# Kernel tuning notes

Measured on AMD Instinct MI355X. Metric: run time of the kernel, lower is better.

## Reference

```python
"""Hybrid decoder trunk: DEPTH layers, each
  x = x + 1/2 * SwiGLU_1(RMSNorm(x))                       (macaron half-step FFN)
  x = x + W_out [ SSD | SWA-GQA+sinks+T5 bias | chunked SGU ] (RMSNorm(x) W_in)
  x = x + 1/2 * SwiGLU_2(RMSNorm(x))                       (macaron half-step FFN)
followed by a final RMSNorm.  All token mixers are causal.
Input  x: (BATCH, SEQ, D_MODEL) float32.  Output: (BATCH, SEQ, D_MODEL).
"""
import math
import jax, jax.numpy as jnp
from jax import lax
import numpy as np

D_MODEL = 1024
BATCH = 8
SEQ = 4096
DEPTH = 2

D_MIX = D_MODEL
SSD_HEADS = 8
SSD_HEAD_DIM = 64
SSD_INNER = SSD_HEADS * SSD_HEAD_DIM
SSD_GROUPS = 2
SSD_STATE = 128
SSD_CONV = 4
SSD_CHUNK = 128
SSD_XBC = SSD_INNER + 2 * SSD_GROUPS * SSD_STATE
ATT_Q_HEADS = 4
ATT_KV_HEADS = 2
ATT_HEAD_DIM = 64
ATT_WIDTH = ATT_Q_HEADS * ATT_HEAD_DIM
ATT_KV_WIDTH = ATT_KV_HEADS * ATT_HEAD_DIM
WINDOW = 128
REL_BUCKETS = 32
REL_MAX_DIST = 128
GM_GROUPS = 4
GM_GROUP_DIM = 64
GM_WIDTH = GM_GROUPS * GM_GROUP_DIM
GM_CHUNK = 128
D_FF = 2816
EPS = 1e-6

OFF_Z = 0
OFF_XBC = OFF_Z + SSD_INNER
OFF_DT = OFF_XBC + SSD_XBC
OFF_Q = OFF_DT + SSD_HEADS
OFF_K = OFF_Q + ATT_WIDTH
OFF_V = OFF_K + ATT_KV_WIDTH
OFF_U = OFF_V + ATT_KV_WIDTH
OFF_GV = OFF_U + GM_WIDTH
D_IN_PROJ = OFF_GV + GM_WIDTH


def rmsnorm(x, w):
    xf = x.astype(jnp.float32)
    y = xf * lax.rsqrt(jnp.mean(xf * xf, axis=-1, keepdims=True) + EPS)
    return (y * w.astype(jnp.float32)).astype(x.dtype)


def layernorm(x, w, b):
    xf = x.astype(jnp.float32)
    mu = jnp.mean(xf, axis=-1, keepdims=True)
    xc = xf - mu
    y = xc * lax.rsqrt(jnp.mean(xc * xc, axis=-1, keepdims=True) + EPS)
    return (y * w.astype(jnp.float32) + b.astype(jnp.float32)).astype(x.dtype)


def swiglu(x, w_gate, w_up, w_down):
    return (jax.nn.silu(x @ w_gate) * (x @ w_up)) @ w_down


def causal_depthwise_conv(x, w, b):
    c = x.shape[-1]
    y = lax.conv_general_dilated(
        x, w.astype(x.dtype)[:, None, :], window_strides=(1,),
        padding=[(SSD_CONV - 1, 0)], dimension_numbers=("NWC", "WIO", "NWC"),
        feature_group_count=c)
    return y + b.astype(x.dtype)


def ssd_mixer(z, xbc_raw, dt_raw, conv_w, conv_b, dt_bias, a_log, d_skip, norm_w):
    """Mamba-2 SSD. z: (B,S,512), xbc_raw: (B,S,1024), dt_raw: (B,S,8)."""
    bsz, s, _ = z.shape
    L, G, N, P = SSD_CHUNK, SSD_GROUPS, SSD_STATE, SSD_HEAD_DIM
    hpg = SSD_HEADS // G
    nc = s // L
    xbc = jax.nn.silu(causal_depthwise_conv(xbc_raw, conv_w, conv_b))
    x = xbc[..., :SSD_INNER].reshape(bsz, nc, L, G, hpg, P)
    bm = xbc[..., SSD_INNER:SSD_INNER + G * N].reshape(bsz, nc, L, G, N)
    cm = xbc[..., SSD_INNER + G * N:].reshape(bsz, nc, L, G, N)
    dt = jax.nn.softplus(dt_raw.astype(jnp.float32) + dt_bias.astype(jnp.float32))
    dt = dt.reshape(bsz, nc, L, G, hpg)
    a = dt * (-jnp.exp(a_log.astype(jnp.float32))).reshape(G, hpg)
    a_cs = jnp.cumsum(a, axis=2)
    xdt = x * dt[..., None].astype(x.dtype)
    causal = jnp.tril(jnp.ones((L, L), dtype=bool))[None, None, :, :, None, None]
    seg = a_cs[:, :, :, None] - a_cs[:, :, None]
    decay = jnp.exp(jnp.where(causal, seg, -jnp.inf)).astype(x.dtype)
    cb = jnp.einsum('bclgn,bcsgn->bclsg', cm, bm)
    y_diag = jnp.einsum('bclsgh,bcsghp->bclghp', cb[..., None] * decay, xdt)
    decay_end = jnp.exp(a_cs[:, :, -1:] - a_cs).astype(x.dtype)
    states = jnp.einsum('bclgn,bclghp->bcghpn', bm, xdt * decay_end[..., None])
    chunk_decay = jnp.exp(a_cs[:, :, -1])

    def step(carry, inp):
        st, dec = inp
        return carry * dec[..., None, None] + st, carry

    init = jnp.zeros((bsz, G, hpg, P, N), jnp.float32)
    _, prev = lax.scan(step, init, (jnp.swapaxes(states.astype(jnp.float32), 0, 1),
                                    jnp.swapaxes(chunk_decay, 0, 1)))
    prev = jnp.swapaxes(prev, 0, 1).astype(x.dtype)
    y_off = jnp.einsum('bclgn,bcghpn->bclghp', cm, prev) * jnp.exp(a_cs)[..., None].astype(x.dtype)
    y = y_diag + y_off + x * d_skip.astype(x.dtype).reshape(G, hpg)[:, :, None]
    y = y.reshape(bsz, s, SSD_INNER)
    return rmsnorm(y * jax.nn.silu(z), norm_w)


def rel_bucket_band():
    """Static T5 causal bucket ids and validity for a (WINDOW, 2*WINDOW) band."""
    W = WINDOW
    dist = np.arange(W)[:, None] - np.arange(2 * W)[None, :] + W
    n = np.maximum(dist, 0)
    max_exact = REL_BUCKETS // 2
    large = max_exact + (np.log(np.maximum(n, 1) / max_exact) / np.log(REL_MAX_DIST / max_exact)
                         * (REL_BUCKETS - max_exact)).astype(np.int32)
    large = np.minimum(large, REL_BUCKETS - 1)
    bucket = np.where(n < max_exact, n, large).astype(np.int32)
    valid = (dist >= 0) & (dist < W)
    return bucket, valid


def swa_attention(q, k, v, sinks, rel_table):
    """Sliding-window GQA with per-head sinks and T5 relative bias, banded blocks.
    q: (B,S,256), k/v: (B,S,128), sinks: (4,), rel_table: (32,4)."""
    bsz, s, _ = q.shape
    W, KV, Dh = WINDOW, ATT_KV_HEADS, ATT_HEAD_DIM
    G = ATT_Q_HEADS // KV
    nb = s // W
    q = q.reshape(bsz, nb, W, KV, G, Dh)
    k = k.reshape(bsz, nb, W, KV, Dh)
    v = v.reshape(bsz, nb, W, KV, Dh)
    pad = ((0, 0), (1, 0), (0, 0), (0, 0), (0, 0))
    kk = jnp.concatenate([jnp.pad(k, pad)[:, :-1], k], axis=2)
    vv = jnp.concatenate([jnp.pad(v, pad)[:, :-1], v], axis=2)
    scores = jnp.einsum('bnqhgd,bnkhd->bnhgqk', q, kk).astype(jnp.float32) / math.sqrt(Dh)
    bucket, valid = rel_bucket_band()
    bias = rel_table.astype(jnp.float32)[bucket]
    bias = jnp.transpose(bias, (2, 0, 1)).reshape(KV, G, W, 2 * W)
    first_ok = np.arange(2 * W) >= W
    mask = jnp.asarray(valid)[None] & ((jnp.arange(nb) > 0)[:, None, None] | jnp.asarray(first_ok)[None, None])
    scores = jnp.where(mask[None, :, None, None], scores + bias, -jnp.inf)
    sink = sinks.astype(jnp.float32).reshape(KV, G)[None, None, :, :, None, None]
    m = jnp.maximum(jnp.max(scores, axis=-1, keepdims=True), sink)
    p = jnp.exp(scores - m)
    p = p / (jnp.sum(p, axis=-1, keepdims=True) + jnp.exp(sink - m))
    out = jnp.einsum('bnhgqk,bnkhd->bnqhgd', p.astype(vv.dtype), vv)
    return out.reshape(bsz, s, ATT_WIDTH)


def chunk_sgu(u, gv, ln_w, ln_b, w_s, b_s):
    """Causal chunked spatial gating: u * (tril(W_s) v + b) within 128-position chunks.
    u, gv: (B,S,256); w_s: (4,128,128); b_s: (4,128)."""
    bsz, s, _ = u.shape
    C = GM_CHUNK
    nc = s // C
    u = jax.nn.gelu(u)
    gv = layernorm(jax.nn.gelu(gv), ln_w, ln_b).reshape(bsz, nc, C, GM_GROUPS, GM_GROUP_DIM)
    w = w_s * jnp.tril(jnp.ones((C, C), dtype=w_s.dtype))[None]
    mixed = jnp.einsum('gts,bcsgd->bctgd', w, gv) + jnp.transpose(b_s)[None, None, :, :, None]
    return u * mixed.reshape(bsz, s, GM_WIDTH)


def setup_inputs(seed: int = 0) -> dict:
    key = jax.random.key(seed)
    ks = jax.random.split(key, 32)

    def nrm(k, shape, scale):
        return jax.random.normal(k, shape, jnp.float32) * scale

    def gain(k, shape):
        return 1.0 + 0.02 * jax.random.normal(k, shape, jnp.float32)

    dt = jnp.exp(jax.random.uniform(ks[10], (DEPTH, SSD_HEADS), jnp.float32)
                 * (math.log(0.1) - math.log(0.001)) + math.log(0.001))
    return {
        "x": jax.random.normal(ks[0], (BATCH, SEQ, D_MODEL), jnp.float32),
        "ffn1_norm": gain(ks[1], (DEPTH, D_MODEL)),
        "ffn1_w_gate": nrm(ks[2], (DEPTH, D_MODEL, D_FF), D_MODEL ** -0.5),
        "ffn1_w_up": nrm(ks[3], (DEPTH, D_MODEL, D_FF), D_MODEL ** -0.5),
        "ffn1_w_down": nrm(ks[4], (DEPTH, D_FF, D_MODEL), D_FF ** -0.5),
        "mix_norm": gain(ks[5], (DEPTH, D_MODEL)),
        "w_in": nrm(ks[6], (DEPTH, D_MODEL, D_IN_PROJ), D_MODEL ** -0.5),
        "conv_w": nrm(ks[7], (DEPTH, SSD_CONV, SSD_XBC), SSD_CONV ** -0.5),
        "conv_b": nrm(ks[8], (DEPTH, SSD_XBC), 0.02),
        "dt_bias": dt + jnp.log(-jnp.expm1(-dt)),
        "a_log": jnp.log(jax.random.uniform(ks[11], (DEPTH, SSD_HEADS), jnp.float32, 1.0, 16.0)),
        "d_skip": gain(ks[12], (DEPTH, SSD_HEADS)),
        "ssd_norm": gain(ks[13], (DEPTH, SSD_INNER)),
        "attn_sinks": nrm(ks[14], (DEPTH, ATT_Q_HEADS), 0.5),
        "rel_bias": nrm(ks[15], (REL_BUCKETS, ATT_Q_HEADS), 0.5),
        "attn_out_norm": gain(ks[16], (DEPTH, ATT_WIDTH)),
        "sgu_ln_w": gain(ks[17], (DEPTH, GM_WIDTH)),
        "sgu_ln_b": nrm(ks[18], (DEPTH, GM_WIDTH), 0.02),
        "sgu_w": nrm(ks[19], (DEPTH, GM_GROUPS, GM_CHUNK, GM_CHUNK), GM_CHUNK ** -0.5),
        "sgu_b": 1.0 + nrm(ks[20], (DEPTH, GM_GROUPS, GM_CHUNK), 0.1),
        "sgu_out_norm": gain(ks[21], (DEPTH, GM_WIDTH)),
        "w_out": nrm(ks[22], (DEPTH, D_MIX, D_MODEL), D_MIX ** -0.5),
        "ffn2_norm": gain(ks[23], (DEPTH, D_MODEL)),
        "ffn2_w_gate": nrm(ks[24], (DEPTH, D_MODEL, D_FF), D_MODEL ** -0.5),
        "ffn2_w_up": nrm(ks[25], (DEPTH, D_MODEL, D_FF), D_MODEL ** -0.5),
        "ffn2_w_down": nrm(ks[26], (DEPTH, D_FF, D_MODEL), D_FF ** -0.5),
        "final_norm": gain(ks[27], (D_MODEL,)),
    }


def reference(x, ffn1_norm, ffn1_w_gate, ffn1_w_up, ffn1_w_down, mix_norm, w_in,
              conv_w, conv_b, dt_bias, a_log, d_skip, ssd_norm, attn_sinks, rel_bias,
              attn_out_norm, sgu_ln_w, sgu_ln_b, sgu_w, sgu_b, sgu_out_norm, w_out,
              ffn2_norm, ffn2_w_gate, ffn2_w_up, ffn2_w_down, final_norm):
    for l in range(DEPTH):
        x = x + 0.5 * swiglu(rmsnorm(x, ffn1_norm[l]), ffn1_w_gate[l], ffn1_w_up[l], ffn1_w_down[l])
        h = rmsnorm(x, mix_norm[l])
        proj = h @ w_in[l]
        y_ssd = ssd_mixer(proj[..., OFF_Z:OFF_XBC], proj[..., OFF_XBC:OFF_DT],
                          proj[..., OFF_DT:OFF_Q], conv_w[l], conv_b[l], dt_bias[l],
                          a_log[l], d_skip[l], ssd_norm[l])
        y_att = rmsnorm(swa_attention(proj[..., OFF_Q:OFF_K], proj[..., OFF_K:OFF_V],
                                      proj[..., OFF_V:OFF_U], attn_sinks[l], rel_bias),
                        attn_out_norm[l])
        y_sgu = rmsnorm(chunk_sgu(proj[..., OFF_U:OFF_GV], proj[..., OFF_GV:],
                                  sgu_ln_w[l], sgu_ln_b[l], sgu_w[l], sgu_b[l]),
                        sgu_out_norm[l])
        x = x + jnp.concatenate([y_ssd, y_att, y_sgu], axis=-1) @ w_out[l]
        x = x + 0.5 * swiglu(rmsnorm(x, ffn2_norm[l]), ffn2_w_gate[l], ffn2_w_up[l], ffn2_w_down[l])
    return rmsnorm(x, final_norm)
```

## Files before the change

### kernel.hip

```cpp
#include <hip/hip_runtime.h>
#include <hip/hip_cooperative_groups.h>
#include <cstdio>
#include <cstdint>
namespace cg = cooperative_groups;
namespace pg8 {
#define PG8_LAS __attribute__((address_space(3)))
typedef unsigned short bf16_t;
typedef short bf16x8 __attribute__((ext_vector_type(8)));
typedef float f32x4 __attribute__((ext_vector_type(4)));
typedef unsigned u32x4 __attribute__((ext_vector_type(4)));
constexpr int BM = 256, BK = 64, HALF = 128, HTB = HALF * BK * 2  , STAGE_BYTES = 8 * HTB, NXCD = 8, WGM = 8;

__host__ __device__ __forceinline__ int lds_byte(int r, int c) { const int st = (r >> 4) * 2 + (c >> 5), rr = r & 15, cc = c & 31, ob = rr * 64 + cc * 2; return st * 1024 + (ob ^ (((ob >> 9) & 1) << 5)); }
__host__ __device__ __forceinline__ void stage_rc(int b, int& R, int& C) { const int st = b / 1024, sb = b % 1024, swz = sb ^ (((sb >> 9) & 1) << 5); R = (st >> 1) * 16 + swz / 64; C = (st & 1) * 32 + (swz % 64) / 2; }
__host__ __device__ __forceinline__ int perm32(int rho) { const int n = rho >> 4, i = rho & 15; return 8 * (i >> 2) + 4 * n + (i & 3); }

struct Unit { int pm, pn; };
struct Gemm { const bf16_t* A; const bf16_t* Bt; int M, N, K; };

struct StaticOrder {
    int nM, nN, nwg, G, c;
    __host__ __device__ void init(int M, int N, int G_, int c_) { nM = M / BM; nN = N / BM; nwg = nM * nN; G = G_; c = c_; }
    __host__ __device__ bool next(int i, Unit& u) const {
        const long L = (long)i * G + c; if (L >= nwg) return false;
// ... 120 lines not shown
#undef PG8_STAGE
#undef PG8_LDA
#undef PG8_LDB
#undef PG8_MMA
#undef PG8_WAIT_V
#undef PG8_WAIT_L
#undef PG8_BAR
#undef PG8_SCHED
}
}

#define LAS __attribute__((address_space(3)))
#define DI __device__ __forceinline__
typedef unsigned short bf16;
typedef short bf16x8 __attribute__((ext_vector_type(8)));
typedef float f32x4 __attribute__((ext_vector_type(4)));
typedef unsigned u32x4 __attribute__((ext_vector_type(4)));
typedef unsigned u32x2 __attribute__((ext_vector_type(2)));

constexpr int BATCH = 8, SEQ = 4096, DM = 1024, MTOK = BATCH * SEQ, DFF = 2816, DEPTH = 2;
constexpr int NGU = 2 * DFF;
constexpr int NPROJ = 2816;
constexpr int DINP = 2568;
constexpr int PC_Z = 0, PC_XBC = 512, PC_Q = 1536, PC_K = 1792, PC_V = 1920, PC_U = 2048, PC_GV = 2304, PC_DT = 2560;
constexpr int NCH = 32;
constexpr float EPS = 1e-6f;
constexpr size_t MiB = 1u << 20;
constexpr size_t WS_BAR = 65536, WS_CD = 0, WS_SSQ = 89 * MiB, WS_MSSQ = 3 * MiB, WS_DTRAW = 5 * MiB, WS_SGUW = 6 * MiB, WS_W = 8 * MiB;
constexpr size_t WL_GU1 = 0, WL_D1 = 11 * MiB, WL_IN = WL_D1 + 5632 * 1024, WL_OUT = WL_IN + 5632 * 1024, WL_GU2 = WL_OUT + 2 * MiB, WL_D2 = WL_GU2 + 11 * MiB, WL_SIZE = WL_D2 + 5632 * 1024;
constexpr size_t WS_XB = 96 * MiB, WS_ST = 96 * MiB, WS_ACT = 160 * MiB, WS_YG = 160 * MiB, WS_YCAT = 224 * MiB, WS_PV = 288 * MiB, WS_PROJ = 336 * MiB, WS_END = 512 * MiB;
static_assert(WS_W + 2 * WL_SIZE <= WS_XB, "weights fit");
constexpr int LDS_BYTES = 147456;
#ifndef PH
#define PH 2047
#endif

__device__ const unsigned char T5_BUCKET[128] = {0,1,2,3,4,5,6,7,8,9,10,11,12,13,14,15,16,16,16,17,17,18,18,18,19,19,19,20,20,20,20,21,21,21,21,22,22,22,22,22,23,23,23,23,23,23,24,24,24,24,24,24,25,25,25,25,25,25,25,26,26,26,26,26,26,26,26,27,27,27,27,27,27,27,27,27,27,28,28,28,28,28,28,28,28,28,28,29,29,29,29,29,29,29,29,29,29,29,29,30,30,30,30,30,30,30,30,30,30,30,30,30,30,31,31,31,31,31,31,31,31,31,31,31,31,31,31,31};

DI float bf2f(unsigned short b) { return __uint_as_float((unsigned)b << 16); }
typedef float f32x2_t __attribute__((ext_vector_type(2)));
typedef __bf16 bf16x2_t __attribute__((ext_vector_type(2)));
DI unsigned pk2(float lo, float hi) { const f32x2_t v = {lo, hi}; const bf16x2_t b = __builtin_convertvector(v, bf16x2_t); return __builtin_bit_cast(unsigned, b); }
DI unsigned short f2bf(float f) { return (unsigned short)(pk2(f, 0.f) & 0xffffu); }
DI void unpack8(u32x4 r, float (&v)[8]) {
    v[0] = __uint_as_float(r.x << 16); v[1] = __uint_as_float(r.x & 0xffff0000u); v[2] = __uint_as_float(r.y << 16); v[3] = __uint_as_float(r.y & 0xffff0000u);
    v[4] = __uint_as_float(r.z << 16); v[5] = __uint_as_float(r.z & 0xffff0000u); v[6] = __uint_as_float(r.w << 16); v[7] = __uint_as_float(r.w & 0xffff0000u);
}
DI u32x4 pack8(const float (&v)[8]) { u32x4 r; r.x = pk2(v[0], v[1]); r.y = pk2(v[2], v[3]); r.z = pk2(v[4], v[5]); r.w = pk2(v[6], v[7]); return r; }
DI float fast_sigmoid(float x) { return __builtin_amdgcn_rcpf(1.f + __builtin_amdgcn_exp2f(-1.4426950409f * x)); }
DI float silu_f(float x) { return x * fast_sigmoid(x); }
DI float gelu_f(float x) { const float u = 1.5957691216f * (x + 0.044715f * x * x * x); return x * fast_sigmoid(u); }
DI int opaque_tid() { int t; asm volatile("v_mov_b32 %0, %1" : "=v"(t) : "v"((int)threadIdx.x)); return t; }
#define PHASE_IDS() const int tid = opaque_tid(), lane = tid & 63, r16 = lane & 15, q4 = lane >> 4; (void)r16; (void)q4; (void)tid
DI float wave_sum(float v) {
#pragma unroll
    for (int o = 1; o < 64; o <<= 1) v += __shfl_xor(v, o);
    return v;
}
DI float sum16(float v) { v += __shfl_xor(v, 1); v += __shfl_xor(v, 2); v += __shfl_xor(v, 4); v += __shfl_xor(v, 8); return v; }
DI float max16(float v) { v = fmaxf(v, __shfl_xor(v, 1)); v = fmaxf(v, __shfl_xor(v, 2)); v = fmaxf(v, __shfl_xor(v, 4)); v = fmaxf(v, __shfl_xor(v, 8)); return v; }
DI f32x4 mfma16(bf16x8 a, bf16x8 b, f32x4 c) { return __builtin_amdgcn_mfma_f32_16x16x32_bf16(a, b, c, 0, 0, 0); }
DI bf16x8 lds_frag(const LAS bf16* base, int row, int stride, int k) { return *(const LAS bf16x8*)(base + row * stride + k); }
DI float rstd4(f32x4 p) { return rsqrtf(((p.x + p.y) + (p.z + p.w)) * (1.f / DM) + EPS); }
DI float row_rstd(const float* ssq, unsigned row) { return rstd4(*(const f32x4*)(ssq + row * 4u)); }

using pg8::Unit;
struct EpiSwiglu {
    static constexpr bool PERM = true, AFTER_DRAIN = false;
    bf16* O; const float* ssq;
    DI void operator()(const f32x4 (&acc)[2][2][4][2], const Unit& u, int wr, int wc, int fr, int fq) const {
        const unsigned row0 = u.pm * 256 + wr * 64 + fr; const unsigned col0 = u.pn * 128 + wc * 32 + 8 * fq;
        float rs8[8];
        {
            f32x4 p8[8];
#pragma unroll
            for (int k = 0; k < 8; ++k) p8[k] = *(const f32x4*)(ssq + (row0 + (k >> 2) * 128 + (k & 3) * 16) * 4u);
#pragma unroll
            for (int k = 0; k < 8; ++k) rs8[k] = rstd4(p8[k]);
        }
        unsigned row = row0;
#pragma unroll
        for (int ai = 0; ai < 2; ++ai) {
#pragma unroll
            for (int m = 0; m < 4; ++m) {
                const float rs = rs8[ai * 4 + m];
                float h[8];
#pragma unroll
                for (int n = 0; n < 2; ++n)
#pragma unroll
                    for (int i = 0; i < 4; ++i) { const float g = acc[ai][0][m][n][i] * rs, uu = acc[ai][1][m][n][i] * rs; h[n * 4 + i] = g * uu * fast_sigmoid(g); }
                *(u32x4*)(O + (row * (unsigned)DFF + col0)) = pack8(h);
                asm volatile("" : "+v"(row));
                row += 16;
            }
            row += 64;
        }
    }
};
struct EpiResid {
    static constexpr bool PERM = true, AFTER_DRAIN = false;
    bf16* xb; float* ssq; float alpha; LAS float* red;
    DI void operator()(const f32x4 (&acc)[2][2][4][2], const Unit& u, int wr, int wc, int fr, int fq) const {
        unsigned row = u.pm * 256 + wr * 64 + fr; const unsigned col0 = u.pn * 256 + wc * 32 + 8 * fq;
#pragma unroll
        for (int ai = 0; ai < 2; ++ai) {
            u32x4 bv[4][2];
#pragma unroll
            for (int m = 0; m < 4; ++m)
#pragma unroll
                for (int bj = 0; bj < 2; ++bj) bv[m][bj] = *(const u32x4*)(xb + ((row + 16 * m) * (unsigned)DM + col0 + bj * 128));
#pragma unroll
            for (int m = 0; m < 4; ++m) {
                float ss = 0.f; const unsigned off0 = row * (unsigned)DM + col0;
#pragma unroll
                for (int bj = 0; bj < 2; ++bj) {
                    float o[8]; unpack8(bv[m][bj], o);
#pragma unroll
                    for (int n = 0; n < 2; ++n)
#pragma unroll
                        for (int i = 0; i < 4; ++i) { o[n * 4 + i] += acc[ai][bj][m][n][i] * alpha; ss += o[n * 4 + i] * o[n * 4 + i]; }
                    *(u32x4*)(xb + (off0 + bj * 128)) = pack8(o);
                }
                ss += __shfl_xor(ss, 16); ss += __shfl_xor(ss, 32);
                if (fq == 0) red[(ai * 128 + wr * 64 + m * 16 + fr) * 4 + wc] = ss;
                asm volatile("" : "+v"(row));
                row += 16;
            }
            asm volatile("" ::: "memory");
            row += 64;
        }
        asm volatile("s_waitcnt lgkmcnt(0)" ::: "memory"); __builtin_amdgcn_s_barrier(); asm volatile("" ::: "memory");
        const int t = (wr * 4 + wc) * 64 + fq * 16 + fr;
        if (t < 256) { const f32x4 p = *(const LAS f32x4*)(red + t * 4); ssq[(u.pm * 256 + t) * 4u + u.pn] = (p.x + p.y) + (p.z + p.w); }
    }
};
struct EpiProj {
    static constexpr bool PERM = true, AFTER_DRAIN = false;
    bf16* O; const float* ssq;
    DI void operator()(const f32x4 (&acc)[2][2][4][2], const Unit& u, int wr, int wc, int fr, int fq) const {
        const unsigned row0 = u.pm * 256 + wr * 64 + fr; const unsigned col0 = u.pn * 256 + wc * 32 + 8 * fq;
        float rs8[8];
        {
            f32x4 p8[8];
#pragma unroll
            for (int k = 0; k < 8; ++k) p8[k] = *(const f32x4*)(ssq + (row0 + (k >> 2) * 128 + (k & 3) * 16) * 4u);
#pragma unroll
            for (int k = 0; k < 8; ++k) rs8[k] = rstd4(p8[k]);
        }
        unsigned row = row0;
#pragma unroll
        for (int ai = 0; ai < 2; ++ai) {
#pragma unroll
            for (int m = 0; m < 4; ++m) {
                const float rs = rs8[ai * 4 + m];
#pragma unroll
                for (int bj = 0; bj < 2; ++bj) {
                    float h[8];
#pragma unroll
                    for (int n = 0; n < 2; ++n)
#pragma unroll
                        for (int i = 0; i < 4; ++i) h[n * 4 + i] = acc[ai][bj][m][n][i] * rs;
                    *(u32x4*)(O + (row * (unsigned)NPROJ + col0 + bj * 128)) = pack8(h);
                }
                asm volatile("" : "+v"(row));
                row += 16;
            }
            row += 64;
        }
    }
};

DI const float* src_col(int kind, const float* g, const float* u, int n) {
    if (kind == 0) return g + n;
    if (kind == 1) { const int t = n >> 8, w = n & 255; return (w < 128) ? g + 128 * t + w : u + 128 * t + (w - 128); }
    if (n < 1536) return g + n;
    if (n < 2560) return g + n + 8;
    if (n < 2568) return g + 1536 + (n - 2560);
    return nullptr;
}
DI void transpose_item(int kind, const float* g, const float* u, int ldn, int K, int Np, const float* kscale, bf16* WT, LAS float* scr, int item, int lane) {
    const int nblk = Np / 32, kb = item / nblk, nb = item % nblk, k0 = 64 * kb, n0 = 32 * nb;
    const float* colp = src_col(kind, g, u, n0 + (lane & 31));
    float v[32];
    if (colp) {
        const float* p = colp + (size_t)(k0 + (lane >> 5)) * ldn;
#pragma unroll
        for (int i = 0; i < 32; ++i) v[i] = p[(size_t)(2 * i) * ldn];
    } else {
#pragma unroll
        for (int i = 0; i < 32; ++i) v[i] = 0.f;
    }
#pragma unroll
    for (int i = 0; i < 32; ++i) scr[(2 * i + (lane >> 5)) * 33 + (lane & 31)] = v[i];
    asm volatile("s_waitcnt lgkmcnt(0)" ::: "memory");
    const int c = lane & 7;
    float ks[8];
    if (kscale) { const f32x4 a = *(const f32x4*)(kscale + k0 + 8 * c), b2 = *(const f32x4*)(kscale + k0 + 8 * c + 4); ks[0] = a.x; ks[1] = a.y; ks[2] = a.z; ks[3] = a.w; ks[4] = b2.x; ks[5] = b2.y; ks[6] = b2.z; ks[7] = b2.w; }
    else {
#pragma unroll
        for (int i = 0; i < 8; ++i) ks[i] = 1.f;
    }
// ... 79 lines not shown
#pragma unroll
        for (unsigned j = 0; j < 16; ++j) { const unsigned c = xb_ld(&bar[XB_XCNT(j)]); sum += c; cnt += (c > 0u) ? 1u : 0u; mine = (j == x) ? c : mine; }
        if (sum == G) break;
        __builtin_amdgcn_s_sleep(1);
        if ((++sp & 255u) == 0u) { if (xb_ld(&bar[XB_TMO])) break; if (sp > XB_SPIN_CAP) { atomicAdd(&bar[XB_TMO], 1u); break; } }
    }
    nloc = mine > 0u ? mine : 1u; nx = cnt > 0u ? cnt : 1u;
}

__device__ __forceinline__ void xcd_barrier(const XcdBarrier& b) {
    asm volatile("s_waitcnt vmcnt(0)" ::: "memory");
    __syncthreads();
    if (threadIdx.x == 0) {
        unsigned* bar = b.bar;
        __builtin_amdgcn_s_waitcnt(0);
        unsigned nloc = b.st[0], nx = b.st[1];
        if (nloc == 0u) { xcd_barrier_complete(bar, b.x, nloc, nx); b.st[0] = nloc; b.st[1] = nx; }
        const unsigned old = xb_add(&bar[XB_XSUB(b.x)], 1u);
        const unsigned gen = old / nloc;
        if (old + 1u == (gen + 1u) * nloc) {
            __builtin_amdgcn_fence(__ATOMIC_RELEASE, "agent");
            asm volatile("s_waitcnt vmcnt(0)" ::: "memory");
            const unsigned og = xb_add(&bar[XB_TOP], 1u);
            const unsigned tg = og / nx;
            if (og + 1u == (tg + 1u) * nx) xb_add(&bar[XB_TOPGEN], 1u);
            else XB_SPIN(xb_ld(&bar[XB_TOPGEN]) == tg, bar);
            __builtin_amdgcn_fence(__ATOMIC_ACQUIRE, "agent");
            xb_add(&bar[XB_XGEN(b.x)], 1u);
            asm volatile("s_waitcnt vmcnt(0)" ::: "memory");
        } else {
            XB_SPIN(xb_ld(&bar[XB_XGEN(b.x)]) == gen, bar);
            __builtin_amdgcn_fence(__ATOMIC_ACQUIRE, "agent");
            asm volatile("s_waitcnt vmcnt(0)" ::: "memory");
        }
    }
    __syncthreads();
}

struct Args { const float* in[27]; float* out; unsigned char* ws; };

__global__ void __launch_bounds__(512, 2) fwd_megakernel(Args args) {
    extern __shared__ __attribute__((aligned(16))) unsigned char lds_raw[];
    LAS unsigned char* lds = (LAS unsigned char*)lds_raw;
    cg::grid_group grid = cg::this_grid();
    if (args.ws == nullptr) grid.sync();
    volatile LAS unsigned* bst = (volatile LAS unsigned*)(lds + 147440);
    if (threadIdx.x < 4) bst[threadIdx.x] = 0u;
    __syncthreads();
    (void)xcd_barrier_post((unsigned*)(args.ws + WS_BAR), bst);
#define GRID_SYNC() do { XcdBarrier b_; b_.bar = (unsigned*)(args.ws + WS_BAR); b_.x = xb_xcc_id(); b_.st = (volatile LAS unsigned*)(lds + 147440); xcd_barrier(b_); } while (0)
    const int wave = __builtin_amdgcn_readfirstlane((int)threadIdx.x >> 6);
    const int G = gridDim.x, bid = blockIdx.x;
    const int gw = bid * 8 + wave, NGW = G * 8;
    const bool xsw = (G == 256);
    unsigned char* ws = args.ws;
    float* ssq = (float*)(ws + WS_SSQ);     float* mss_g = (float*)(ws + WS_MSSQ);   float* mss_a = mss_g + (size_t)2 * MTOK * 4;   float* dtraw = (float*)(ws + WS_DTRAW); float* CD = (float*)(ws + WS_CD);
    bf16* sguW = (bf16*)(ws + WS_SGUW);
    bf16* xb = (bf16*)(ws + WS_XB); float* ST = args.out;     bf16* actb = (bf16*)(ws + WS_ACT); bf16* Yg = (bf16*)(ws + WS_YG); bf16* ycat = (bf16*)(ws + WS_YCAT);
    bf16* PV = (bf16*)(ws + WS_PV); bf16* proj = (bf16*)(ws + WS_PROJ);

#if PH & 1
#ifndef PROREP
#define PROREP 1
#endif
#ifndef SYNCREP
#define SYNCREP 0
#endif
    for (int rep_ = 0; rep_ < SYNCREP; ++rep_) GRID_SYNC();
    for (int rep_ = 0; rep_ < PROREP; ++rep_) {
        PHASE_IDS();
        LAS float* scr = (LAS float*)(lds + wave * 16384);
        for (int mi = 0; mi < 12; ++mi) {
            const int l = mi / 6, t = mi % 6;
            const float* g; const float* u = nullptr; const float* ks = nullptr; int kind = 0, ldn, K, Np; bf16* WT = (bf16*)(ws + WS_W + (size_t)l * WL_SIZE);
            if (t == 0)      { g = args.in[2] + (size_t)l * DM * DFF; u = args.in[3] + (size_t)l * DM * DFF; ks = args.in[1] + l * DM; kind = 1; ldn = DFF; K = DM; Np = NGU; WT += WL_GU1 / 2; }
            else if (t == 1) { g = args.in[4] + (size_t)l * DFF * DM; ldn = DM; K = DFF; Np = DM; WT += WL_D1 / 2; }
            else if (t == 2) { g = args.in[6] + (size_t)l * DM * DINP; ks = args.in[5] + l * DM; kind = 2; ldn = DINP; K = DM; Np = NPROJ; WT += WL_IN / 2; }
            else if (t == 3) { g = args.in[21] + (size_t)l * DM * DM; ldn = DM; K = DM; Np = DM; WT += WL_OUT / 2; }
            else if (t == 4) { g = args.in[23] + (size_t)l * DM * DFF; u = args.in[24] + (size_t)l * DM * DFF; ks = args.in[22] + l * DM; kind = 1; ldn = DFF; K = DM; Np = NGU; WT += WL_GU2 / 2; }
            else             { g = args.in[25] + (size_t)l * DFF * DM; ldn = DM; K = DFF; Np = DM; WT += WL_D2 / 2; }
            const int nitems = (K / 64) * (Np / 32);
            for (int it = gw; it < nitems; it += NGW) transpose_item(kind, g, u, ldn, K, Np, ks, WT, scr, it, lane);
        }
        for (int i = bid * 512 + tid; i < DEPTH * 4 * 128 * 128; i += G * 512) { const int t = (i >> 7) & 127, s = i & 127; sguW[i] = f2bf(s <= t ? args.in[18][i] : 0.f); }
        const float* x = args.in[0];
        for (int m0 = gw; m0 < MTOK; m0 += 4 * NGW) {
            f32x4 v[4][4];
#pragma unroll
            for (int r = 0; r < 4; ++r) { const int m = min(m0 + r * NGW, MTOK - 1); const f32x4* xr = (const f32x4*)(x + (size_t)m * DM) + 2 * lane;
#pragma unroll
                for (int j = 0; j < 2; ++j) { v[r][2 * j] = xr[128 * j]; v[r][2 * j + 1] = xr[128 * j + 1]; } }
#pragma unroll
            for (int r = 0; r < 4; ++r) { const int m = m0 + r * NGW; if (m < MTOK) {
                float sq = 0.f; u32x4* o16 = (u32x4*)(xb + (size_t)m * DM) + lane;
#pragma unroll
                for (int j = 0; j < 2; ++j) { const f32x4 t = v[r][2 * j], t2 = v[r][2 * j + 1];
                    sq += ((t.x * t.x + t.y * t.y) + (t.z * t.z + t.w * t.w)) + ((t2.x * t2.x + t2.y * t2.y) + (t2.z * t2.z + t2.w * t2.w));
                    u32x4 w; w.x = pk2(t.x, t.y); w.y = pk2(t.z, t.w); w.z = pk2(t2.x, t2.y); w.w = pk2(t2.z, t2.w); o16[64 * j] = w; }
                sq = wave_sum(sq);
                if (lane == 0) *(f32x4*)(ssq + (size_t)m * 4) = (f32x4){sq, 0.f, 0.f, 0.f}; } }
        }
    }
#endif
    GRID_SYNC();

    for (int layer = 0; layer < DEPTH; ++layer) {
        const bf16* Wl = (const bf16*)(ws + WS_W + (size_t)layer * WL_SIZE);
        for (int half = 0; half < 2; ++half) {
#if PH & 2
#ifndef UPREP
#define UPREP 1
#endif
            for (int rep_ = 0; rep_ < UPREP; ++rep_) {
                pg8::Gemm g{xb, Wl + (half ? WL_GU2 : WL_GU1) / 2, MTOK, NGU, DM}; pg8::StaticOrder S; S.init(MTOK, NGU, G, bid);
                EpiSwiglu E{actb, ssq + (size_t)(3 * layer + 2 * half) * MTOK * 4};
                pg8::gemm_phase<EpiSwiglu, pg8::StaticOrder, true, true>(lds, g, S, E);
            }
            GRID_SYNC();
            {
                pg8::Gemm g{actb, Wl + (half ? WL_D2 : WL_D1) / 2, MTOK, DM, DFF}; pg8::StaticOrder S; S.init(MTOK, DM, G, bid);
                EpiResid E{xb, ssq + (size_t)(3 * layer + 2 * half + 1) * MTOK * 4, 0.5f, (LAS float*)(lds + 131072)};
                pg8::gemm_phase<EpiResid, pg8::StaticOrder, true, true>(lds, g, S, E);
            }
            GRID_SYNC();
            if (half == 1) break;

#endif
#if PH & 4
            {
                pg8::Gemm g{xb, Wl + WL_IN / 2, MTOK, 2560, DM}; pg8::StaticOrder S; S.init(MTOK, 2560, G, bid);
                EpiProj E{proj, ssq + (size_t)(3 * layer + 1) * MTOK * 4};
                pg8::gemm_phase<EpiProj, pg8::StaticOrder, true, true>(lds, g, S, E);
            }
            {
                PHASE_IDS();
                const float* ssq_in = ssq + (size_t)(3 * layer + 1) * MTOK * 4;
                const bf16* wdt = Wl + WL_IN / 2 + (size_t)(2560 + r16) * DM + q4 * 8;
                for (int rb = gw; rb < MTOK / 16; rb += NGW) {
                    const bf16* xa = xb + (size_t)(rb * 16 + r16) * DM + q4 * 8;
                    f32x4 acc = (f32x4){0.f, 0.f, 0.f, 0.f};
#pragma unroll 8
                    for (int ks = 0; ks < 32; ++ks) acc = mfma16(*(const bf16x8*)(xa + ks * 32), *(const bf16x8*)(wdt + ks * 32), acc);
                    if (r16 < 8) {
#pragma unroll
                        for (int j = 0; j < 4; ++j) { const unsigned row = rb * 16 + q4 * 4 + j; dtraw[row * 8u + r16] = acc[j] * row_rstd(ssq_in, row); }
                    }
                }
            }
            GRID_SYNC();

            const float* conv_w = args.in[7] + layer * 4 * 1024; const float* conv_b = args.in[8] + layer * 1024;
#endif
#ifndef MIXREP
#define MIXREP 1
#endif
#ifndef REPMASK
#define REPMASK 0
#endif
            for (int rep_ = 0; rep_ < MIXREP; ++rep_) {
#if PH & 8
            for (int rp_ = 0; rp_ < ((REPMASK & 8) ? 2 : 1); ++rp_)
            for (int u0_ = bid; u0_ < BATCH * NCH * 2; u0_ += G) {
                PHASE_IDS();
                const int unit = xsw ? ((u0_ & 7) * 64 + ((u0_ & 255) >> 3) + 32 * (u0_ >> 8)) : u0_;
                const int g2 = unit & 1, c = (unit >> 1) & 31, b = unit >> 6;
                const size_t grow0 = (size_t)b * SEQ + c * 128;
                LAS bf16* xT = (LAS bf16*)lds;
                LAS bf16* BTs = (LAS bf16*)(lds + 69632);
                LAS float* s_dt = (LAS float*)(lds + 104448); LAS float* s_acs = s_dt + 512;
                u32x4 Rraw[19]; f32x4 Rw[8]; f32x4 Rb[2]; float dx[4] = {0.f, 0.f, 0.f, 0.f};
#pragma unroll
                for (int i = 0; i < 19; ++i) Rraw[i] = (u32x4){0u, 0u, 0u, 0u};
#pragma unroll
                for (int i = 0; i < 8; ++i) Rw[i] = (f32x4){0.f, 0.f, 0.f, 0.f};
                Rb[0] = (f32x4){0.f, 0.f, 0.f, 0.f}; Rb[1] = (f32x4){0.f, 0.f, 0.f, 0.f};
                const int cgi = tid >> 3, l0 = (tid & 7) * 16;
                if (wave < 4) conv_load(Rraw, Rw, Rb, proj, conv_w, conv_b, PC_XBC + g2 * 256 + cgi * 8, grow0, c, l0);
                else if (wave < 6) conv_load(Rraw, Rw, Rb, proj, conv_w, conv_b, PC_XBC + 512 + g2 * 128 + (cgi - 32) * 8, grow0, c, l0);
                else {
#pragma unroll
                    for (int k = 0; k < 2; ++k) { const int h = g2 * 4 + (wave - 6) * 2 + k; const float dtb = args.in[9][layer * 8 + h];
                        dx[2 * k] = dtraw[(grow0 + 2 * lane) * 8 + h] + dtb; dx[2 * k + 1] = dtraw[(grow0 + 2 * lane + 1) * 8 + h] + dtb; }
#pragma unroll
                    for (int k = 0; k < 2; ++k) { const int hh = (wave - 6) * 2 + k; ssd_dt_acs_wave(dx[2 * k], dx[2 * k + 1], -__expf(args.in[10][layer * 8 + g2 * 4 + hh]), s_dt + hh * 128, s_acs + hh * 128, lane); }
                }
                __syncthreads();
                if (wave < 4) {
                    const int hh = cgi >> 3, pl = (cgi & 7) * 8; const float acs_end = s_acs[hh * 128 + 127];
                    LAS bf16* dst = xT + hh * (64 * 136);
                    conv_apply(Rraw, Rw, Rb, l0, [&](int l, const float (&o)[8]) {
                        const float sc = s_dt[hh * 128 + l] * __expf(acs_end - s_acs[hh * 128 + l]);
#pragma unroll
                        for (int i = 0; i < 8; ++i) dst[(pl + i) * 136 + l] = f2bf(o[i] * sc); });
                } else if (wave < 6) {
                    const int nl = (cgi - 32) * 8;
                    conv_apply(Rraw, Rw, Rb, l0, [&](int l, const float (&o)[8]) {
#pragma unroll
                        for (int i = 0; i < 8; ++i) BTs[(nl + i) * 136 + l] = f2bf(o[i]); });
                }
                __syncthreads();
                {
                    bf16x8 bfr[4];
#pragma unroll
                    for (int ks = 0; ks < 4; ++ks) bfr[ks] = lds_frag(BTs, 16 * wave + r16, 136, ks * 32 + q4 * 8);
#pragma unroll
                    for (int hh = 0; hh < 4; ++hh) {
                        f32x4 acc[4];
#pragma unroll
                        for (int pt = 0; pt < 4; ++pt) acc[pt] = (f32x4){0.f, 0.f, 0.f, 0.f};
#pragma unroll
                        for (int ks = 0; ks < 4; ++ks)
#pragma unroll
                            for (int pt = 0; pt < 4; ++pt) acc[pt] = mfma16(bfr[ks], lds_frag(xT + hh * (64 * 136), 16 * pt + r16, 136, ks * 32 + q4 * 8), acc[pt]);
                        const int unit8 = ((b * NCH + c) * 8) + g2 * 4 + hh;
                        float* st = ST + (size_t)unit8 * 8192;
#pragma unroll
                        for (int pt = 0; pt < 4; ++pt) *(f32x4*)(st + (16 * pt + r16) * 128 + 16 * wave + q4 * 4) = acc[pt];
                    }
                }
                if (tid < 4) CD[((b * NCH + c) * 2 + g2) * 32 + tid] = __expf(s_acs[tid * 128 + 127]);
                __syncthreads();
            }
#endif
#if PH & 16
            for (int rp_ = 0; rp_ < ((REPMASK & 16) ? 2 : 1); ++rp_)
            for (int u0_ = bid; u0_ < BATCH * NCH; u0_ += G) {
                PHASE_IDS();
                const int unit = xsw ? ((u0_ & 7) * 32 + (u0_ >> 3)) : u0_;
                const int nb = unit & 31, b = unit >> 5;
                const size_t grow0 = (size_t)b * SEQ + nb * 128;
                LAS bf16* Ks = (LAS bf16*)lds; LAS bf16* VT = (LAS bf16*)(lds + 36864); LAS bf16* Ps = (LAS bf16*)(lds + 72704) + wave * (16 * 168);
                LAS float* s_bias = (LAS float*)(lds + 115712);
                s_bias[tid] = args.in[14][T5_BUCKET[tid & 127] * 4 + (tid >> 7)];
                for (int it = tid; it < 64 * 24; it += 512) { const int d = it / 24, j = 256 + it % 24; VT[d * 280 + j] = 0; }
                f32x4 og[4][4]; float ssr[4] = {0.f, 0.f, 0.f, 0.f};
#pragma unroll
                for (int kvh = 0; kvh < 2; ++kvh) {
                    if (kvh) __syncthreads();
                    {
                        u32x4 kq[4], vq[4];
#pragma unroll
                        for (int k = 0; k < 4; ++k) {
                            const int it = tid + 512 * k, j = it >> 3, d8 = (it & 7) * 8;
                            kq[k] = (u32x4){0u, 0u, 0u, 0u}; vq[k] = (u32x4){0u, 0u, 0u, 0u};
                            if (nb > 0 || j >= 128) { const bf16* src = proj + (grow0 + j - 128) * NPROJ + kvh * 64 + d8; kq[k] = *(const u32x4*)(src + PC_K); vq[k] = *(const u32x4*)(src + PC_V); }
                        }
#pragma unroll
                        for (int k = 0; k < 4; ++k) {
                            const int it = tid + 512 * k, j = it >> 3, d8 = (it & 7) * 8;
                            *(LAS u32x4*)(Ks + j * 72 + d8) = kq[k];
                            const unsigned vw[4] = {vq[k].x, vq[k].y, vq[k].z, vq[k].w};
#pragma unroll
                            for (int i = 0; i < 4; ++i) { VT[(d8 + 2 * i) * 280 + j] = (bf16)(vw[i] & 0xffffu); VT[(d8 + 2 * i + 1) * 280 + j] = (bf16)(vw[i] >> 16); }
                        }
                    }
                    __syncthreads();
#pragma unroll
                    for (int g = 0; g < 2; ++g) {
                        const int hq = kvh * 2 + g;
                        const float sink = args.in[13][layer * 4 + hq];
                        const bf16* qp = proj + (grow0 + 16 * wave + r16) * NPROJ + PC_Q + hq * 64 + q4 * 8;
                        const bf16x8 aq0 = *(const bf16x8*)qp, aq1 = *(const bf16x8*)(qp + 32);
                        f32x4 sc[9];
#pragma unroll
                        for (int kk = 0; kk < 9; ++kk) {
                            const int krow = 16 * (wave + kk) + r16;
                            f32x4 a = (f32x4){0.f, 0.f, 0.f, 0.f};
                            a = mfma16(aq0, lds_frag(Ks, krow, 72, q4 * 8), a);
                            a = mfma16(aq1, lds_frag(Ks, krow, 72, 32 + q4 * 8), a);
                            sc[kk] = a;
                        }
                        float sm[4];
#pragma unroll
                        for (int j = 0; j < 4; ++j) {
                            const int i = 16 * wave + q4 * 4 + j; float m = -INFINITY;
#pragma unroll
                            for (int kk = 0; kk < 9; ++kk) {
                                const int jk = 16 * (wave + kk) + r16, dist = i - jk + 128;
                                const bool ok = (dist >= 0) && (dist < 128) && (nb > 0 || jk >= 128);
                                const float sv = ok ? sc[kk][j] * 0.125f + s_bias[hq * 128 + (dist & 127)] : -INFINITY;
                                sc[kk][j] = sv; m = fmaxf(m, sv);
                            }
                            m = fmaxf(max16(m), sink);
                            float su = 0.f;
#pragma unroll
                            for (int kk = 0; kk < 9; ++kk) { const float p = __expf(sc[kk][j] - m); sc[kk][j] = p; su += p; }
                            sm[j] = sum16(su) + __expf(sink - m);
                        }
#pragma unroll
                        for (int kk = 0; kk < 9; ++kk)
#pragma unroll
                            for (int j = 0; j < 4; ++j) Ps[(q4 * 4 + j) * 168 + kk * 16 + r16] = f2bf(sc[kk][j]);
                        *(LAS u32x2*)(Ps + (lane >> 2) * 168 + 144 + (lane & 3) * 4) = (u32x2){0u, 0u};
                        f32x4 oa[4];
#pragma unroll
                        for (int dt = 0; dt < 4; ++dt) oa[dt] = (f32x4){0.f, 0.f, 0.f, 0.f};
#pragma unroll
                        for (int ks = 0; ks < 5; ++ks) {
                            const bf16x8 pa = lds_frag(Ps, r16, 168, ks * 32 + q4 * 8);
#pragma unroll
                            for (int dt = 0; dt < 4; ++dt) oa[dt] = mfma16(pa, lds_frag(VT, 16 * dt + r16, 280, 16 * wave + ks * 32 + q4 * 8), oa[dt]);
                        }
#pragma unroll
                        for (int j = 0; j < 4; ++j) { const float inv = 1.f / sm[j];
#pragma unroll
                            for (int dt = 0; dt < 4; ++dt) { const float o = oa[dt][j] * inv; ssr[j] += o * o; og[hq][dt][j] = o; } }
                    }
                }
#pragma unroll
                for (int hq = 0; hq < 4; ++hq) {
#pragma unroll
                    for (int j = 0; j < 4; ++j) {
                        const size_t row = grow0 + 16 * wave + q4 * 4 + j; float ss = 0.f;
#pragma unroll
                        for (int dt = 0; dt < 4; ++dt) { const float o = og[hq][dt][j]; ss += o * o; Yg[row * DM + 512 + hq * 64 + 16 * dt + r16] = f2bf(o); }
                        ss = sum16(ss);
                        if (r16 == 0) mss_a[(size_t)hq * MTOK + row] = ss;
                    }
                }
                __syncthreads();
            }
#endif
#if PH & 32
            for (int rp_ = 0; rp_ < ((REPMASK & 32) ? 2 : 1); ++rp_)
            for (int u0_ = bid; u0_ < BATCH * NCH; u0_ += G) {
                PHASE_IDS();
                const int unit = xsw ? ((u0_ & 7) * 32 + (u0_ >> 3)) : u0_;
                const int c = unit & 31, b = unit >> 5;
                const size_t grow0 = (size_t)b * SEQ + c * 128;
                LAS bf16* vnT = (LAS bf16*)lds;
                LAS bf16* Us = (LAS bf16*)(lds + 69632);
                const int l = tid >> 2, sub = tid & 3;
                u32x4 gvr[8], ur[8]; bf16x8 wa[4][4];
                {
                    const bf16* src = proj + (grow0 + l) * NPROJ + PC_GV + sub * 64;
#pragma unroll
                    for (int k = 0; k < 8; ++k) gvr[k] = *(const u32x4*)(src + 8 * k);
#pragma unroll
                    for (int k = 0; k < 8; ++k) { const int it = tid + 512 * k, t = it >> 5, c8 = (it & 31) * 8; ur[k] = *(const u32x4*)(proj + (grow0 + t) * NPROJ + PC_U + c8); }
                }
                {
                    float v[64]; float sm = 0.f;
#pragma unroll
                    for (int k = 0; k < 8; ++k) { float t8[8]; unpack8(gvr[k], t8);
#pragma unroll
                        for (int i = 0; i < 8; ++i) { v[8 * k + i] = gelu_f(t8[i]); sm += v[8 * k + i]; } }
                    sm += __shfl_xor(sm, 1); sm += __shfl_xor(sm, 2);
                    const float mean = sm * (1.f / 256.f); float qv = 0.f;
#pragma unroll
                    for (int i = 0; i < 64; ++i) { const float d = v[i] - mean; qv += d * d; }
                    qv += __shfl_xor(qv, 1); qv += __shfl_xor(qv, 2);
                    const float rstd = rsqrtf(qv * (1.f / 256.f) + EPS);
                    const float* lw = args.in[16] + layer * 256 + sub * 64; const float* lb = args.in[17] + layer * 256 + sub * 64;
                    LAS bf16* dst = vnT + sub * (64 * 136) + l;
#pragma unroll
                    for (int i = 0; i < 64; ++i) dst[i * 136] = f2bf((v[i] - mean) * rstd * lw[i] + lb[i]);
                }
#pragma unroll
                for (int k = 0; k < 8; ++k) { const int it = tid + 512 * k, t = it >> 5, c8 = (it & 31) * 8; *(LAS u32x4*)(Us + t * 264 + c8) = ur[k]; }
#pragma unroll
                for (int gi = 0; gi < 4; ++gi)
#pragma unroll
                    for (int ks = 0; ks < 4; ++ks) wa[gi][ks] = *(const bf16x8*)(sguW + (size_t)(layer * 4 + gi) * 16384 + (16 * wave + r16) * 128 + ks * 32 + q4 * 8);
                __syncthreads();
                {
                    f32x4 og[4][4]; float ss[4] = {0.f, 0.f, 0.f, 0.f};
#pragma unroll
                    for (int gi = 0; gi < 4; ++gi) {
                        f32x4 acc[4];
#pragma unroll
                        for (int dt = 0; dt < 4; ++dt) acc[dt] = (f32x4){0.f, 0.f, 0.f, 0.f};
#pragma unroll
                        for (int ks = 0; ks < 4; ++ks) {
                            if (2 * ks <= wave) {
#pragma unroll
                                for (int dt = 0; dt < 4; ++dt) acc[dt] = mfma16(wa[gi][ks], lds_frag(vnT + gi * (64 * 136), 16 * dt + r16, 136, ks * 32 + q4 * 8), acc[dt]);
                            }
                        }
#pragma unroll
                        for (int j = 0; j < 4; ++j) {
                            const int t = 16 * wave + q4 * 4 + j; const float bs = args.in[19][(layer * 4 + gi) * 128 + t];
#pragma unroll
                            for (int dt = 0; dt < 4; ++dt) {
                                const float uu = gelu_f(bf2f(Us[t * 264 + gi * 64 + 16 * dt + r16]));
                                const float o = uu * (acc[dt][j] + bs); ss[j] += o * o; og[gi][dt][j] = o;
                            }
                        }
                    }
                    float rs[4];
#pragma unroll
                    for (int j = 0; j < 4; ++j) rs[j] = rsqrtf(sum16(ss[j]) * (1.f / 256.f) + EPS);
#pragma unroll
                    for (int gi = 0; gi < 4; ++gi)
#pragma unroll
                        for (int dt = 0; dt < 4; ++dt) {
                            const int col = gi * 64 + 16 * dt + r16; const float nw = args.in[20][layer * 256 + col];
#pragma unroll
                            for (int j = 0; j < 4; ++j) ycat[(grow0 + 16 * wave + q4 * 4 + j) * DM + 768 + col] = f2bf(og[gi][dt][j] * rs[j] * nw);
                        }
                }
                __syncthreads();
            }
            GRID_SYNC();
#endif
#if PH & 64
            for (int rp_ = 0; rp_ < ((REPMASK & 64) ? 2 : 1); ++rp_)
            { PHASE_IDS();
            for (int e = (xsw ? ((bid & 7) * 32 + (bid >> 3)) : bid) * 512 + tid; e < BATCH * 8 * 2048; e += G * 512) {
                const int i4 = e & 2047, h = (e >> 11) & 7, b = e >> 14;
                f32x4 carry = (f32x4){0.f, 0.f, 0.f, 0.f};
#pragma unroll 8
                for (int c = 0; c < NCH; ++c) {
                    const int unit = (b * NCH + c) * 8 + h;
                    const f32x4 st = *(const f32x4*)(ST + (size_t)unit * 8192 + i4 * 4); const float dec = CD[((b * NCH + c) * 2 + (h >> 2)) * 32 + (h & 3)];
                    u32x2 w; w.x = pk2(carry.x, carry.y); w.y = pk2(carry.z, carry.w); *(u32x2*)(PV + (size_t)unit * 8192 + i4 * 4) = w;
                    carry = carry * dec + st;
                }
            } }
            GRID_SYNC();
#endif
#if PH & 128
            for (int rp_ = 0; rp_ < ((REPMASK & 128) ? 2 : 1); ++rp_)
            for (int u0_ = bid; u0_ < BATCH * NCH * 2; u0_ += G) {
                PHASE_IDS();
                const int unit = xsw ? ((u0_ & 7) * 64 + ((u0_ & 255) >> 3) + 32 * (u0_ >> 8)) : u0_;
                const int g2 = unit & 1, c = (unit >> 1) & 31, b = unit >> 6;
                const size_t grow0 = (size_t)b * SEQ + c * 128;
                LAS bf16* Cs = (LAS bf16*)lds; LAS bf16* Bs = (LAS bf16*)(lds + 34816); LAS bf16* Ms = Bs;
                LAS bf16* xT = (LAS bf16*)(lds + 69632);
                LAS float* s_dt = (LAS float*)(lds + 139264); LAS float* s_acs = s_dt + 512;
                u32x4 Rraw[19]; f32x4 Rw[8]; f32x4 Rb[2]; float dx0 = 0.f, dx1 = 0.f;
                const int cgi = tid >> 3, l0 = (tid & 7) * 16;
                if (wave < 4) {
                    conv_load(Rraw, Rw, Rb, proj, conv_w, conv_b, PC_XBC + g2 * 256 + cgi * 8, grow0, c, l0);
                    const int h = g2 * 4 + wave; const float dtb = args.in[9][layer * 8 + h];
                    dx0 = dtraw[(grow0 + 2 * lane) * 8 + h] + dtb; dx1 = dtraw[(grow0 + 2 * lane + 1) * 8 + h] + dtb;
                } else if (wave < 6) conv_load(Rraw, Rw, Rb, proj, conv_w, conv_b, PC_XBC + 512 + g2 * 128 + (cgi - 32) * 8, grow0, c, l0);
                else conv_load(Rraw, Rw, Rb, proj, conv_w, conv_b, PC_XBC + 768 + g2 * 128 + (cgi - 48) * 8, grow0, c, l0);
                if (wave < 4) {
                    const int hh = cgi >> 3, pl = (cgi & 7) * 8;
                    LAS bf16* dst = xT + hh * (64 * 136);
                    conv_apply(Rraw, Rw, Rb, l0, [&](int l, const float (&o)[8]) {
#pragma unroll
                        for (int i = 0; i < 8; ++i) dst[(pl + i) * 136 + l] = f2bf(o[i]); });
                    ssd_dt_acs_wave(dx0, dx1, -__expf(args.in[10][layer * 8 + g2 * 4 + wave]), s_dt + wave * 128, s_acs + wave * 128, lane);
                } else if (wave < 6) {
                    const int nl = (cgi - 32) * 8;
                    conv_apply(Rraw, Rw, Rb, l0, [&](int l, const float (&o)[8]) { *(LAS u32x4*)(Bs + l * 136 + nl) = pack8(o); });
                } else {
                    const int nl = (cgi - 48) * 8;
                    conv_apply(Rraw, Rw, Rb, l0, [&](int l, const float (&o)[8]) { *(LAS u32x4*)(Cs + l * 136 + nl) = pack8(o); });
                }
                __syncthreads();
                {
                    const int lrow = 16 * wave + r16;
                    bf16x8 ca[4];
#pragma unroll
                    for (int ks = 0; ks < 4; ++ks) ca[ks] = lds_frag(Cs, lrow, 136, ks * 32 + q4 * 8);
                    f32x4 cbr[8];
#pragma unroll
                    for (int st = 0; st < 8; ++st) {
                        cbr[st] = (f32x4){0.f, 0.f, 0.f, 0.f};
                        if (st <= wave) {
#pragma unroll
                            for (int ks = 0; ks < 4; ++ks) cbr[st] = mfma16(ca[ks], lds_frag(Bs, 16 * st + r16, 136, ks * 32 + q4 * 8), cbr[st]);
                        }
                    }
                    __syncthreads();
#pragma unroll 1
                    for (int hh = 0; hh < 4; ++hh) {
                        const int h = g2 * 4 + hh; const int unit8 = ((b * NCH + c) * 8) + h;
                        bf16x8 pvf[4][4];
                        {
                            const bf16* pv = PV + (size_t)unit8 * 8192;
#pragma unroll
                            for (int ks = 0; ks < 4; ++ks)
#pragma unroll
                                for (int pt = 0; pt < 4; ++pt) pvf[ks][pt] = *(const bf16x8*)(pv + (16 * pt + r16) * 128 + ks * 32 + q4 * 8);
// ... 145 lines not shown
```

Measured before the change: 3.164 ms.

## Cache per-row RMS scales in LDS across GEMM tiles and drop XCD unit swizzle

The SwiGLU and in-projection GEMM epilogues now keep the per-row rstd values in a small per-wave LDS table tagged by the M tile index. They recompute from global sum-of-squares only when the tile row changes, so repeated N tiles sharing the same M block skip those global loads. Separately, the XCD-aware remapping of work units in the mixer phases is removed and plain block-strided indexing is used instead. The cache adds LDS use at a fixed offset that could collide with other buffers. Dropping the swizzle may change L2 locality across XCDs.

```diff
diff --git a/kernel.hip b/kernel.hip
--- a/kernel.hip
+++ b/kernel.hip
@@ -196,6 +196,7 @@
 DI float gelu_f(float x) { const float u = 1.5957691216f * (x + 0.044715f * x * x * x); return x * fast_sigmoid(u); }
 DI int opaque_tid() { int t; asm volatile("v_mov_b32 %0, %1" : "=v"(t) : "v"((int)threadIdx.x)); return t; }
 #define PHASE_IDS() const int tid = opaque_tid(), lane = tid & 63, r16 = lane & 15, q4 = lane >> 4; (void)r16; (void)q4; (void)tid
+DI bool lane0_() { return (opaque_tid() & 63) == 0; }
 DI float wave_sum(float v) {
 #pragma unroll
     for (int o = 1; o < 64; o <<= 1) v += __shfl_xor(v, o);
@@ -209,19 +210,26 @@
 DI float row_rstd(const float* ssq, unsigned row) { return rstd4(*(const f32x4*)(ssq + row * 4u)); }
 
 using pg8::Unit;
+DI void cached_rs8(float (&rs8)[8], const float* ssq, LAS float* rtab, const Unit& u, int wr, int wc, int fr, int fq) {
+    LAS float* tab = rtab + (wr * 4 + wc) * 132;
+    LAS int* tag = (LAS int*)(tab + 128);
+    const int ln = fq * 16 + fr;
+    if (tag[0] != u.pm) {
+#pragma unroll
+        for (int hh = 0; hh < 2; ++hh) { const int k = ln + 64 * hh; const unsigned row = u.pm * 256 + (k >> 6) * 128 + wr * 64 + ((k >> 4) & 3) * 16 + (k & 15);
+            tab[k] = rstd4(*(const f32x4*)(ssq + row * 4u)); }
+        if (ln == 0) tag[0] = u.pm;
+    }
+#pragma unroll
+    for (int k = 0; k < 8; ++k) rs8[k] = tab[(k >> 2) * 64 + (k & 3) * 16 + fr];
+}
+
 struct EpiSwiglu {
     static constexpr bool PERM = true, AFTER_DRAIN = false;
-    bf16* O; const float* ssq;
+    bf16* O; const float* ssq; LAS float* rtab;
     DI void operator()(const f32x4 (&acc)[2][2][4][2], const Unit& u, int wr, int wc, int fr, int fq) const {
         const unsigned row0 = u.pm * 256 + wr * 64 + fr; const unsigned col0 = u.pn * 128 + wc * 32 + 8 * fq;
-        float rs8[8];
-        {
-            f32x4 p8[8];
-#pragma unroll
-            for (int k = 0; k < 8; ++k) p8[k] = *(const f32x4*)(ssq + (row0 + (k >> 2) * 128 + (k & 3) * 16) * 4u);
-#pragma unroll
-            for (int k = 0; k < 8; ++k) rs8[k] = rstd4(p8[k]);
-        }
+        float rs8[8]; cached_rs8(rs8, ssq, rtab, u, wr, wc, fr, fq);
         unsigned row = row0;
 #pragma unroll
         for (int ai = 0; ai < 2; ++ai) {
@@ -280,17 +288,10 @@
 };
 struct EpiProj {
     static constexpr bool PERM = true, AFTER_DRAIN = false;
-    bf16* O; const float* ssq;
+    bf16* O; const float* ssq; LAS float* rtab;
     DI void operator()(const f32x4 (&acc)[2][2][4][2], const Unit& u, int wr, int wc, int fr, int fq) const {
         const unsigned row0 = u.pm * 256 + wr * 64 + fr; const unsigned col0 = u.pn * 256 + wc * 32 + 8 * fq;
-        float rs8[8];
-        {
-            f32x4 p8[8];
-#pragma unroll
-            for (int k = 0; k < 8; ++k) p8[k] = *(const f32x4*)(ssq + (row0 + (k >> 2) * 128 + (k & 3) * 16) * 4u);
-#pragma unroll
-            for (int k = 0; k < 8; ++k) rs8[k] = rstd4(p8[k]);
-        }
+        float rs8[8]; cached_rs8(rs8, ssq, rtab, u, wr, wc, fr, fq);
         unsigned row = row0;
 #pragma unroll
         for (int ai = 0; ai < 2; ++ai) {
@@ -476,7 +477,6 @@
     const int wave = __builtin_amdgcn_readfirstlane((int)threadIdx.x >> 6);
     const int G = gridDim.x, bid = blockIdx.x;
     const int gw = bid * 8 + wave, NGW = G * 8;
-    const bool xsw = (G == 256);
     unsigned char* ws = args.ws;
     float* ssq = (float*)(ws + WS_SSQ);     float* mss_g = (float*)(ws + WS_MSSQ);   float* mss_a = mss_g + (size_t)2 * MTOK * 4;   float* dtraw = (float*)(ws + WS_DTRAW); float* CD = (float*)(ws + WS_CD);
     bf16* sguW = (bf16*)(ws + WS_SGUW);
@@ -537,7 +537,8 @@
 #endif
             for (int rep_ = 0; rep_ < UPREP; ++rep_) {
                 pg8::Gemm g{xb, Wl + (half ? WL_GU2 : WL_GU1) / 2, MTOK, NGU, DM}; pg8::StaticOrder S; S.init(MTOK, NGU, G, bid);
-                EpiSwiglu E{actb, ssq + (size_t)(3 * layer + 2 * half) * MTOK * 4};
+                if (lane0_()) *(LAS int*)((LAS float*)(lds + 135168) + wave * 132 + 128) = -1;
+                EpiSwiglu E{actb, ssq + (size_t)(3 * layer + 2 * half) * MTOK * 4, (LAS float*)(lds + 135168)};
                 pg8::gemm_phase<EpiSwiglu, pg8::StaticOrder, true, true>(lds, g, S, E);
             }
             GRID_SYNC();
@@ -553,7 +554,8 @@
 #if PH & 4
             {
                 pg8::Gemm g{xb, Wl + WL_IN / 2, MTOK, 2560, DM}; pg8::StaticOrder S; S.init(MTOK, 2560, G, bid);
-                EpiProj E{proj, ssq + (size_t)(3 * layer + 1) * MTOK * 4};
+                if (lane0_()) *(LAS int*)((LAS float*)(lds + 135168) + wave * 132 + 128) = -1;
+                EpiProj E{proj, ssq + (size_t)(3 * layer + 1) * MTOK * 4, (LAS float*)(lds + 135168)};
                 pg8::gemm_phase<EpiProj, pg8::StaticOrder, true, true>(lds, g, S, E);
             }
             {
@@ -584,9 +586,8 @@
             for (int rep_ = 0; rep_ < MIXREP; ++rep_) {
 #if PH & 8
             for (int rp_ = 0; rp_ < ((REPMASK & 8) ? 2 : 1); ++rp_)
-            for (int u0_ = bid; u0_ < BATCH * NCH * 2; u0_ += G) {
+            for (int unit = bid; unit < BATCH * NCH * 2; unit += G) {
                 PHASE_IDS();
-                const int unit = xsw ? ((u0_ & 7) * 64 + ((u0_ & 255) >> 3) + 32 * (u0_ >> 8)) : u0_;
                 const int g2 = unit & 1, c = (unit >> 1) & 31, b = unit >> 6;
                 const size_t grow0 = (size_t)b * SEQ + c * 128;
                 LAS bf16* xT = (LAS bf16*)lds;
@@ -648,9 +649,8 @@
 #endif
 #if PH & 16
             for (int rp_ = 0; rp_ < ((REPMASK & 16) ? 2 : 1); ++rp_)
-            for (int u0_ = bid; u0_ < BATCH * NCH; u0_ += G) {
+            for (int unit = bid; unit < BATCH * NCH; unit += G) {
                 PHASE_IDS();
-                const int unit = xsw ? ((u0_ & 7) * 32 + (u0_ >> 3)) : u0_;
                 const int nb = unit & 31, b = unit >> 5;
                 const size_t grow0 = (size_t)b * SEQ + nb * 128;
                 LAS bf16* Ks = (LAS bf16*)lds; LAS bf16* VT = (LAS bf16*)(lds + 36864); LAS bf16* Ps = (LAS bf16*)(lds + 72704) + wave * (16 * 168);
@@ -747,9 +747,8 @@
 #endif
 #if PH & 32
             for (int rp_ = 0; rp_ < ((REPMASK & 32) ? 2 : 1); ++rp_)
-            for (int u0_ = bid; u0_ < BATCH * NCH; u0_ += G) {
+            for (int unit = bid; unit < BATCH * NCH; unit += G) {
                 PHASE_IDS();
-                const int unit = xsw ? ((u0_ & 7) * 32 + (u0_ >> 3)) : u0_;
                 const int c = unit & 31, b = unit >> 5;
                 const size_t grow0 = (size_t)b * SEQ + c * 128;
                 LAS bf16* vnT = (LAS bf16*)lds;
@@ -830,7 +829,7 @@
 #if PH & 64
             for (int rp_ = 0; rp_ < ((REPMASK & 64) ? 2 : 1); ++rp_)
             { PHASE_IDS();
-            for (int e = (xsw ? ((bid & 7) * 32 + (bid >> 3)) : bid) * 512 + tid; e < BATCH * 8 * 2048; e += G * 512) {
+            for (int e = bid * 512 + tid; e < BATCH * 8 * 2048; e += G * 512) {
                 const int i4 = e & 2047, h = (e >> 11) & 7, b = e >> 14;
                 f32x4 carry = (f32x4){0.f, 0.f, 0.f, 0.f};
 #pragma unroll 8
@@ -845,9 +844,8 @@
 #endif
 #if PH & 128
             for (int rp_ = 0; rp_ < ((REPMASK & 128) ? 2 : 1); ++rp_)
-            for (int u0_ = bid; u0_ < BATCH * NCH * 2; u0_ += G) {
+            for (int unit = bid; unit < BATCH * NCH * 2; unit += G) {
                 PHASE_IDS();
-                const int unit = xsw ? ((u0_ & 7) * 64 + ((u0_ & 255) >> 3) + 32 * (u0_ >> 8)) : u0_;
                 const int g2 = unit & 1, c = (unit >> 1) & 31, b = unit >> 6;
                 const size_t grow0 = (size_t)b * SEQ + c * 128;
                 LAS bf16* Cs = (LAS bf16*)lds; LAS bf16* Bs = (LAS bf16*)(lds + 34816); LAS bf16* Ms = Bs;
```

After: 3.118 ms (median of 2 runs). No clear change (-1.5%).
